# Kernel tuning notes

Measured on AMD Instinct MI355X. Metric: run time of the kernel, lower is better.

Reference implementation:

```python
"""One inference step of a 2-layer hybrid decoder trunk (YOCO-style dual path).

Layer pattern (DEPTH layers, N_A = DEPTH // 2 pooling layers, then N_B = DEPTH - N_A MLA layers):
  A layer : h += pool_scale * GroupLinear(causal multi-scale mean pool(u) - u),  u = RMSNorm(h)
  B layer : h += MLA(RMSNorm(h)) attending to ONE shared compressed latent + rotary key,
            computed once from the stream after the last A layer (incl. its MLP and PLE add)
  every layer then: h += W2 relu(W1 RMSNorm(h))^2 ;  h += sigmoid(RMSNorm(h) Wg) * (p[i] Wp)
  final RMSNorm.

Inputs:
  x_prompt (BATCH, SEQ, D_MODEL), x_sample (DEC_BATCH, DEC_SEQ, D_MODEL)
  p_prompt (DEPTH, BATCH, SEQ, PLE_DIM), p_sample (DEPTH, DEC_BATCH, DEC_SEQ, PLE_DIM)
  state_pool (N_A, DEC_BATCH, POOL_BUF, D_MODEL): last POOL_BUF normalised pooling inputs
  cache_latent (N_POOL_PAGES, PAGE_SIZE, KV_RANK), cache_krope (N_POOL_PAGES, PAGE_SIZE, QK_ROPE): paged
  page_table (DEC_BATCH, PAST_LEN // PAGE_SIZE) int32, then the weights.

Returns the tuple
  (y_prompt (BATCH, SEQ, D_MODEL),
   y_sample (DEC_BATCH, DEC_SEQ, D_MODEL),
   pool_prompt (N_A, BATCH, POOL_BUF, D_MODEL),
   pool_sample (N_A, DEC_BATCH, POOL_BUF, D_MODEL),
   latent_prompt (BATCH, SEQ, KV_RANK), krope_prompt (BATCH, SEQ, QK_ROPE),
   latent_sample (DEC_BATCH, DEC_SEQ, KV_RANK), krope_sample (DEC_BATCH, DEC_SEQ, QK_ROPE))
"""
import math
import jax, jax.numpy as jnp
from jax import lax

D_MODEL = 1024
BATCH = 2
SEQ = 8192
DEPTH = 2
DEC_BATCH = 128
DEC_SEQ = 8
PAST_LEN = 8192
PAGE_SIZE = 128

N_A = DEPTH // 2
N_B = DEPTH - N_A
POOL_WINDOWS = (2, 4, 8, 16)
POOL_GROUPS = 4
POOL_GC = D_MODEL // POOL_GROUPS
POOL_BUF = max(POOL_WINDOWS) - 1
N_HEADS = D_MODEL // 128
Q_RANK = 3 * D_MODEL // 8
KV_RANK = D_MODEL // 4
QK_NOPE = 128
QK_ROPE = 64
V_DIM = 128
SM_SCALE = 1.0 / math.sqrt(QK_NOPE + QK_ROPE)
ROPE_THETA = 10000.0
D_FF = 4 * D_MODEL
PLE_DIM = 256
Q_BLOCK = 128
NORM_EPS = 1e-6
NEG_INF = -1e30


def _rmsnorm(x, g):
    xf = x.astype(jnp.float32)
    y = xf * lax.rsqrt(jnp.mean(xf * xf, axis=-1, keepdims=True) + NORM_EPS)
    return (y * g.astype(jnp.float32)).astype(x.dtype)


def _rope(x, pos):
    half = x.shape[-1] // 2
    inv_freq = jnp.power(ROPE_THETA, -jnp.arange(half, dtype=jnp.float32) / half)
    ang = pos.astype(jnp.float32)[:, None] * inv_freq[None, :]
    cos = jnp.cos(ang)[:, None, :]
    sin = jnp.sin(ang)[:, None, :]
    xf = x.astype(jnp.float32)
    x1, x2 = xf[..., :half], xf[..., half:]
    return jnp.concatenate([x1 * cos - x2 * sin, x2 * cos + x1 * sin], axis=-1).astype(x.dtype)


def _pool_mixer(u, buf, start_pos, w_grp, scale):
    T = u.shape[1]
    u_ext = jnp.concatenate([buf.astype(u.dtype), u], axis=1)
    cs = jnp.cumsum(u_ext.astype(jnp.float32), axis=1)
    cs = jnp.concatenate([jnp.zeros_like(cs[:, :1]), cs], axis=1)
    end = cs[:, POOL_BUF + 1:POOL_BUF + 1 + T]
    pos = start_pos + jnp.arange(T)
    uf = u.astype(jnp.float32)
    diffs = []
    for g, w in enumerate(POOL_WINDOWS):
        sl = slice(g * POOL_GC, (g + 1) * POOL_GC)
        win = end[..., sl] - cs[:, POOL_BUF + 1 - w:POOL_BUF + 1 - w + T, sl]
        cnt = jnp.minimum(pos + 1, w).astype(jnp.float32)[None, :, None]
        diffs.append(win / cnt - uf[..., sl])
    d = jnp.stack(diffs, axis=2).astype(u.dtype)
    mixed = jnp.einsum('btgc,gcd->btgd', d, w_grp).reshape(u.shape)
    return mixed * scale, u_ext[:, -POOL_BUF:]


def _shared_kv(h, pos, norm_kv, w_dkv, kv_norm):
    ckr = _rmsnorm(h, norm_kv) @ w_dkv
    c = _rmsnorm(ckr[..., :KV_RANK], kv_norm)
    kr = _rope(ckr[..., KV_RANK:][:, :, None, :], pos)[:, :, 0, :]
    return c, kr


def _mla_queries(u, pos, w_dq, q_norm, w_uq, w_uk):
    cq = _rmsnorm(u @ w_dq, q_norm)
    q = jnp.einsum('btr,rhe->bthe', cq, w_uq)
    q_lat = jnp.einsum('bthn,rhn->bthr', q[..., :QK_NOPE], w_uk)
    return q_lat, _rope(q[..., QK_NOPE:], pos)


def _latent_attend(q_lat, q_rope, parts):
    scores = []
    for c, kr, mask in parts:
        s = (jnp.einsum('bqhr,bkr->bhqk', q_lat, c)
             + jnp.einsum('bqhe,bke->bhqk', q_rope, kr)).astype(jnp.float32) * SM_SCALE
        if mask is not None:
            s = jnp.where(mask, s, NEG_INF)
        scores.append(s)
    probs = jax.nn.softmax(jnp.concatenate(scores, axis=-1), axis=-1)
    outs = []
    off = 0
    for c, _, _ in parts:
        n = c.shape[1]
        outs.append(jnp.einsum('bhqk,bkr->bqhr', probs[..., off:off + n].astype(c.dtype), c))
        off += n
    return sum(outs[1:], outs[0])


def _prompt_attention(q_lat, q_rope, c, kr):
    b, S = q_lat.shape[:2]
    nb = S // Q_BLOCK
    k_pos = jnp.arange(S)

    def blk(args):
        ql, qr, qpos = args
        mask = k_pos[None, :] <= qpos[:, None]
        return _latent_attend(ql, qr, [(c, kr, mask)])

    def split(a):
        return jnp.moveaxis(a.reshape((b, nb, Q_BLOCK) + a.shape[2:]), 1, 0)

    out = lax.map(blk, (split(q_lat), split(q_rope), k_pos.reshape(nb, Q_BLOCK)))
    return jnp.moveaxis(out, 0, 1).reshape((b, S) + out.shape[3:])


def _trunk(x, p, pool_state, past_c, past_kr, start_pos, w):
    T = x.shape[1]
    pos = start_pos + jnp.arange(T)
    h = x
    new_pool = []
    c = kr = None
    for i in range(DEPTH):
        u = _rmsnorm(h, w['norm_mix'][i])
        if i < N_A:
            mix, buf = _pool_mixer(u, pool_state[i], start_pos, w['pool_w'][i], w['pool_scale'][i])
            new_pool.append(buf)
        else:
            j = i - N_A
            q_lat, q_rope = _mla_queries(u, pos, w['w_dq'][j], w['q_norm'][j], w['w_uq'][j], w['w_uk'])
            if past_c is None:
                att = _prompt_attention(q_lat, q_rope, c, kr)
            else:
                causal = jnp.arange(T)[None, :] <= jnp.arange(T)[:, None]
                att = _latent_attend(q_lat, q_rope, [(past_c, past_kr, None), (c, kr, causal)])
            o = jnp.einsum('bqhr,rhv->bqhv', att, w['w_uv'])
            mix = jnp.einsum('bqhv,hvd->bqd', o, w['w_o'][j])
        h = h + mix
        a = jax.nn.relu(_rmsnorm(h, w['norm_mlp'][i]) @ w['w_up'][i])
        h = h + (a * a) @ w['w_down'][i]
        gate = jax.nn.sigmoid(_rmsnorm(h, w['norm_ple'][i]) @ w['w_ple_gate'][i])
        h = h + gate * (p[i] @ w['w_ple_proj'][i])
        if i == N_A - 1:
            c, kr = _shared_kv(h, pos, w['norm_kv'], w['w_dkv'], w['kv_norm'])
    return _rmsnorm(h, w['norm_final']), jnp.stack(new_pool), c, kr


def setup_inputs(seed: int = 0) -> dict:
    key = jax.random.key(seed)
    ks = iter(jax.random.split(key, 40))
    f32 = jnp.float32

    def nrm(shape, scale=1.0):
        return jax.random.normal(next(ks), shape, f32) * scale

    def gain(shape):
        return 1.0 + 0.1 * nrm(shape)

    n_pages = PAST_LEN // PAGE_SIZE
    n_pool = (DEC_BATCH * n_pages * 5) // 4
    page_table = jax.random.permutation(next(ks), n_pool)[:DEC_BATCH * n_pages]
    page_table = page_table.reshape(DEC_BATCH, n_pages).astype(jnp.int32)
    return {
        'x_prompt': nrm((BATCH, SEQ, D_MODEL)),
        'x_sample': nrm((DEC_BATCH, DEC_SEQ, D_MODEL)),
        'p_prompt': nrm((DEPTH, BATCH, SEQ, PLE_DIM)),
        'p_sample': nrm((DEPTH, DEC_BATCH, DEC_SEQ, PLE_DIM)),
        'state_pool': nrm((N_A, DEC_BATCH, POOL_BUF, D_MODEL)),
        'cache_latent': nrm((n_pool, PAGE_SIZE, KV_RANK)),
        'cache_krope': nrm((n_pool, PAGE_SIZE, QK_ROPE)),
        'page_table': page_table,
        'norm_mix': gain((DEPTH, D_MODEL)),
        'norm_mlp': gain((DEPTH, D_MODEL)),
        'norm_ple': gain((DEPTH, D_MODEL)),
        'pool_w': nrm((N_A, POOL_GROUPS, POOL_GC, POOL_GC), POOL_GC ** -0.5),
        'pool_scale': gain((N_A, D_MODEL)),
        'norm_kv': gain((D_MODEL,)),
        'w_dkv': nrm((D_MODEL, KV_RANK + QK_ROPE), D_MODEL ** -0.5),
        'kv_norm': gain((KV_RANK,)),
        'w_uk': nrm((KV_RANK, N_HEADS, QK_NOPE), KV_RANK ** -0.5),
        'w_uv': nrm((KV_RANK, N_HEADS, V_DIM), KV_RANK ** -0.5),
        'w_dq': nrm((N_B, D_MODEL, Q_RANK), D_MODEL ** -0.5),
        'q_norm': gain((N_B, Q_RANK)),
        'w_uq': nrm((N_B, Q_RANK, N_HEADS, QK_NOPE + QK_ROPE), Q_RANK ** -0.5),
        'w_o': nrm((N_B, N_HEADS, V_DIM, D_MODEL), (N_HEADS * V_DIM) ** -0.5),
        'w_up': nrm((DEPTH, D_MODEL, D_FF), D_MODEL ** -0.5),
        'w_down': nrm((DEPTH, D_FF, D_MODEL), D_FF ** -0.5),
        'w_ple_gate': nrm((DEPTH, D_MODEL, D_MODEL), D_MODEL ** -0.5),
        'w_ple_proj': nrm((DEPTH, PLE_DIM, D_MODEL), PLE_DIM ** -0.5),
        'norm_final': gain((D_MODEL,)),
    }


def reference(x_prompt, x_sample, p_prompt, p_sample, state_pool, cache_latent, cache_krope, page_table,
              norm_mix, norm_mlp, norm_ple, pool_w, pool_scale, norm_kv, w_dkv, kv_norm, w_uk, w_uv,
              w_dq, q_norm, w_uq, w_o, w_up, w_down, w_ple_gate, w_ple_proj, norm_final):
    w = dict(norm_mix=norm_mix, norm_mlp=norm_mlp, norm_ple=norm_ple, pool_w=pool_w,
             pool_scale=pool_scale, norm_kv=norm_kv, w_dkv=w_dkv, kv_norm=kv_norm, w_uk=w_uk,
             w_uv=w_uv, w_dq=w_dq, q_norm=q_norm, w_uq=w_uq, w_o=w_o, w_up=w_up, w_down=w_down,
             w_ple_gate=w_ple_gate, w_ple_proj=w_ple_proj, norm_final=norm_final)
    zero_pool = jnp.zeros((N_A, x_prompt.shape[0], POOL_BUF, D_MODEL), x_prompt.dtype)
    y_prompt, pool_prompt, latent_prompt, krope_prompt = _trunk(
        x_prompt, p_prompt, zero_pool, None, None, 0, w)
    b = page_table.shape[0]
    n_past = page_table.shape[1] * PAGE_SIZE
    past_c = cache_latent[page_table].reshape(b, n_past, KV_RANK)
    past_kr = cache_krope[page_table].reshape(b, n_past, QK_ROPE)
    y_sample, pool_sample, latent_sample, krope_sample = _trunk(
        x_sample, p_sample, state_pool, past_c, past_kr, PAST_LEN, w)
    return (y_prompt, y_sample, pool_prompt, pool_sample, latent_prompt, krope_prompt, latent_sample, krope_sample)
```

## Files before the change

### kernel.hip

```cpp
#include <hip/hip_runtime.h>
#include <cstdio>
#include <cstdint>

#ifndef MK_N_LAUNCHES
#define MK_N_LAUNCHES 1
#endif

#define GAS __attribute__((address_space(1)))
#define LAS __attribute__((address_space(3)))
typedef unsigned short bf16_t;
typedef short bf16x8 __attribute__((ext_vector_type(8)));
typedef float f32x4 __attribute__((ext_vector_type(4)));
typedef float f32x16 __attribute__((ext_vector_type(16)));
typedef unsigned u32x2 __attribute__((ext_vector_type(2)));
typedef unsigned u32x4 __attribute__((ext_vector_type(4)));

constexpr int D = 1024, FF = 4096, PLE = 256, SEQ = 8192, NBATCH = 2, DB = 128, DS = 8;
constexpr int MP = NBATCH * SEQ;
constexpr int MS = DB * DS;
constexpr int M = MP + MS;
constexpr int KVR = 256, ROPE = 64, QR = 384, NH = 8, NOPE = 128, VD = 128, QH = NOPE + ROPE;
constexpr int NDKVQ = 768;
constexpr int PAST = 8192, PAGE = 128, NPG = PAST / PAGE;
constexpr float EPS = 1e-6f;
// ... 510 lines not shown
        float w0 = __builtin_amdgcn_exp2f(m0 - mx), w1 = __builtin_amdgcn_exp2f(m1 - mx); const float inv = 1.0f / (w0 * l0 + w1 * l1); w0 *= inv; w1 *= inv;
        const float* p0 = parto + ((size_t)(b * 2 + 0) * 64 + q) * 128 + v; const float* p1 = parto + ((size_t)(b * 2 + 1) * 64 + q) * 128 + v;
        return pack8v(*(const f32x4*)p0 * w0 + *(const f32x4*)p1 * w1, *(const f32x4*)(p0 + 4) * w0 + *(const f32x4*)(p1 + 4) * w1); } };
template <int NCT, int NCG, class Epi, class ALoad>
__device__ __forceinline__ void sg_gemm_l(LAS unsigned char* lds, const ALoad& AL, int apn256, const bf16_t* __restrict__ Bt, int K, int unit, const Epi& E, int tid, int wave, int lane) {
    constexpr int KS = 8 / NCG, W = NCG * NCT * 16, G4 = W / 4;
    static_assert(KS * 64 * W * 4 <= RING_BYTES, "sg_gemm reduction buffer");
    const int mt = unit >> 4, ntile = unit & 15, m0 = mt * 64, n0 = ntile * W;
    const int cg = wave % NCG, kp = wave / NCG, fr = lane & 15, fq = lane >> 4;
    const int Kw = K / KS;
    const int arow = m0 + fr, acol = (n0 >> 8) * apn256 + kp * Kw + 8 * fq;
    const bf16_t* bp = Bt + (size_t)(n0 + cg * NCT * 16 + fr) * K + kp * Kw + 8 * fq;
    f32x4 acc[4][NCT];
#pragma unroll
    for (int m = 0; m < 4; ++m)
#pragma unroll
        for (int n = 0; n < NCT; ++n) acc[m][n] = (f32x4){0.f, 0.f, 0.f, 0.f};
#pragma unroll 4
    for (int kk = 0; kk < Kw; kk += 32) {
        bf16x8 af[4], bfr[NCT];
#pragma unroll
        for (int m = 0; m < 4; ++m) af[m] = AL(arow + 16 * m, acol + kk);
#pragma unroll
        for (int n = 0; n < NCT; ++n) bfr[n] = *(const bf16x8*)(bp + (size_t)(16 * n) * K + kk);
#pragma unroll
        for (int m = 0; m < 4; ++m)
#pragma unroll
            for (int n = 0; n < NCT; ++n) acc[m][n] = __builtin_amdgcn_mfma_f32_16x16x32_bf16(bfr[n], af[m], acc[m][n], 0, 0, 0);
    }
    LAS float* red = (LAS float*)lds;
#pragma unroll
    for (int m = 0; m < 4; ++m)
#pragma unroll
        for (int n = 0; n < NCT; ++n) { const int row = 16 * m + fr, c4 = (cg * NCT * 16 + 16 * n) / 4 + fq;
            *(LAS f32x4*)(red + (size_t)(kp * 64 + row) * W + 4 * (c4 ^ (row & 3))) = acc[m][n]; }
    __syncthreads();
    for (int it = tid; it < 64 * G4; it += 512) {
        const int row = it / G4, c4 = it % G4;
        f32x4 v = *(const LAS f32x4*)(red + (size_t)row * W + 4 * (c4 ^ (row & 3)));
#pragma unroll
        for (int p = 1; p < KS; ++p) v += *(const LAS f32x4*)(red + (size_t)(p * 64 + row) * W + 4 * (c4 ^ (row & 3)));
        if constexpr (Epi::WHOLE_TILE) *(LAS f32x4*)(red + (size_t)row * W + 4 * (c4 ^ (row & 3))) = v;
        else E(MP + m0 + row, n0 + 4 * c4, v, ntile);
    }
    if constexpr (Epi::WHOLE_TILE) {
        __syncthreads();
        for (int it = tid; it < 64 * G4; it += 512) { const int row = it / G4, c4 = it % G4; E.tile(MP + m0 + row, n0, c4, red + (size_t)row * W, row & 3); }
    }
    __syncthreads();
}
template <int NCT, int NCG, class Epi>
__device__ __forceinline__ void sg_gemm(LAS unsigned char* lds, const bf16_t* __restrict__ A, int lda, int apn256, const bf16_t* __restrict__ Bt, int K, int unit, const Epi& E, int tid, int wave, int lane) {
    const SgALoadBf AL{A, lda}; sg_gemm_l<NCT, NCG>(lds, AL, apn256, Bt, K, unit, E, tid, wave, lane);
}
__device__ __forceinline__ float row_rstd16(const float* ssq, int row) {
    const f32x4* s = (const f32x4*)(ssq + (size_t)row * 16); const f32x4 a = s[0], b = s[1], c = s[2], d = s[3];
    const float t = ((a.x + a.y) + (a.z + a.w)) + ((b.x + b.y) + (b.z + b.w)) + ((c.x + c.y) + (c.z + c.w)) + ((d.x + d.y) + (d.z + d.w));
    return 1.0f / sqrtf(t * (1.0f / 1024.0f) + EPS);
}
template <int MODE> struct SgH {
    static constexpr bool WHOLE_TILE = false;
    const float* xs; const float* scale; const float* ssq_in; const bf16_t* proj; const bf16_t* hb_in; bf16_t* hb; float* ssq_out;
    __device__ __forceinline__ void operator()(int row, int col, f32x4 a, int ntile) const {
        const f32x4 bs = (MODE == 0) ? *(const f32x4*)(xs + (size_t)(row - MP) * D + col) : unpk4(*(const u32x2*)(hb_in + (size_t)row * D + col));
        f32x4 o;
        if (MODE == 0) o = bs + *(const f32x4*)(scale + col) * a;
        else if (MODE == 1) o = bs + a;
        else { const float r = row_rstd16(ssq_in, row); const f32x4 pj = unpk4(*(const u32x2*)(proj + (size_t)row * D + col));
            f32x4 gt; gt.x = 1.0f / (1.0f + __expf(-r * a.x)); gt.y = 1.0f / (1.0f + __expf(-r * a.y)); gt.z = 1.0f / (1.0f + __expf(-r * a.z)); gt.w = 1.0f / (1.0f + __expf(-r * a.w));
            o = bs + gt * pj; }
        u32x2 w; w.x = pk2(o.x, o.y); w.y = pk2(o.z, o.w);
        *(u32x2*)(hb + (size_t)row * D + col) = w;
        float sq = (o.x * o.x + o.y * o.y) + (o.z * o.z + o.w * o.w);
        sq += __shfl_xor(sq, 1); sq += __shfl_xor(sq, 2); sq += __shfl_xor(sq, 4); sq += __shfl_xor(sq, 8);
        if ((col & 63) == 0) ssq_out[(size_t)row * 16 + ntile] = sq;
    }
};
struct SgUp {
    static constexpr bool WHOLE_TILE = false;
    const float* ssq_in; bf16_t* abuf;
    __device__ __forceinline__ void operator()(int row, int col, f32x4 a, int) const {
        const float r = row_rstd16(ssq_in, row); a = a * r;
        a.x = fmaxf(a.x, 0.f); a.y = fmaxf(a.y, 0.f); a.z = fmaxf(a.z, 0.f); a.w = fmaxf(a.w, 0.f);
        u32x2 w; w.x = pk2(a.x * a.x, a.y * a.y); w.y = pk2(a.z * a.z, a.w * a.w);
        *(u32x2*)(abuf + (size_t)row * FF + col) = w;
    }
};
template <int MODE> struct SgF32 {
    static constexpr bool WHOLE_TILE = false;
    float* C; int ldc; const float* aux;
    __device__ __forceinline__ void operator()(int row, int col, f32x4 a, int) const {
        const float r = (MODE == 1) ? row_rstd16(aux, row) : (MODE == 2 ? aux[row] : 1.0f);
        *(f32x4*)(C + (size_t)row * ldc + col) = a * r;
    }
};
struct SgBf {
    static constexpr bool WHOLE_TILE = false;
    bf16_t* C; int ldc;
    __device__ __forceinline__ void operator()(int row, int col, f32x4 a, int) const { u32x2 w; w.x = pk2(a.x, a.y); w.y = pk2(a.z, a.w); *(u32x2*)(C + (size_t)row * ldc + col) = w; }
};
struct SgQ {
    static constexpr bool WHOLE_TILE = true;
    const float* rstdq; const float* cs; bf16_t* qbuf; bf16_t* qs;
    __device__ __forceinline__ void operator()(int, int, f32x4, int) const {}
    __device__ __forceinline__ void tile(int row, int n0, int c4, const LAS float* trow, int sw) const {
        const int c = n0 + 4 * c4, hh = c / QH, e = c - hh * QH; const float r = rstdq[row];
// ... 192 lines not shown
        qa_[(ks) & 3] = ((ks) < 16) ? *(const LAS bf16x8*)(qil + 32 * (ks)) : *(const LAS bf16x8*)(qrl + 32 * ((ks) - 16)); } while (0)
#define SA_VLD(dst, vt) do { const LAS unsigned char* vb_ = kb_ + ((vt) >> 2) * 16384 + 8192 * kb; \
        const int c0_ = 4 * ((vt) & 3) + 2 * vsub + (p_ >> 1); \
        const int blo_ = 256 * (4 * gg + q_) + 16 * (c0_ ^ ((q_ << 2) | gg)) + 8 * (p_ & 1); \
        const int bhi_ = 256 * (4 * gg + q_ + 8) + 16 * (c0_ ^ ((q_ << 2) | (gg + 2))) + 8 * (p_ & 1); \
        _Pragma("unroll") for (int s2 = 0; s2 < 2; ++s2) { \
            const s16x4 lo_ = __builtin_amdgcn_ds_read_tr16_b64_v4i16((LAS s16x4*)(vb_ + blo_ + 4096 * s2)); \
            const s16x4 hi_ = __builtin_amdgcn_ds_read_tr16_b64_v4i16((LAS s16x4*)(vb_ + bhi_ + 4096 * s2)); \
            dst[s2] = (bf16x8){lo_[0], lo_[1], lo_[2], lo_[3], hi_[0], hi_[1], hi_[2], hi_[3]}; } } while (0)
#define SA_VMM(src, vt) do { _Pragma("unroll") for (int s2 = 0; s2 < 2; ++s2) O[vt] = __builtin_amdgcn_mfma_f32_32x32x16_bf16(src[s2], pf[s2], O[vt], 0, 0, 0); } while (0)
#define SA_COMPUTE(j, bufo) do { \
        const LAS unsigned char* kb_ = lds + (bufo); \
        f32x16 S0; \
        _Pragma("unroll") for (int i = 0; i < 16; ++i) S0[i] = 0.f; \
        int r32v = r32; asm volatile("" : "+v"(r32v)); \
        const int x_ = ((r32v & 3) << 2) | ((r32v >> 2) & 3); \
        const int krow = 256 * (r32v + 32 * kb) + 16 * ((g ^ x_) & 1), krope = SA_KR + (r32v + 32 * kb) * 144 + g * 16; \
        const LAS unsigned char* qrl = lds + SA_QR + (32 * qt + r32v) * 144 + g * 16; const LAS unsigned char* qil = lds + SA_QI + (32 * qt + r32v) * SA_QI_PITCH + g * 16; \
        bf16x8 ka_[4], qa_[4]; \
        SA_KLD(0); SA_KLD(1); SA_KLD(2); \
        _Pragma("unroll") for (int ks = 0; ks < 20; ++ks) { \
            if (ks + 3 < 20) SA_KLD(ks + 3); \
            __builtin_amdgcn_sched_barrier(0); \
            S0 = __builtin_amdgcn_mfma_f32_32x32x16_bf16(ka_[ks & 3], qa_[ks & 3], S0, 0, 0, 0); \
            __builtin_amdgcn_sched_barrier(0); } \
        if ((j) == 64) { const int tok = (32 * qt + r32) >> 3; asm volatile("" ::: "memory"); \
            _Pragma("unroll") for (int i = 0; i < 16; ++i) { const int key = 32 * kb + crow(i, g); if (key > tok || key >= DS) S0[i] = -1e30f; } } \
        float mx = S0[0]; \
        _Pragma("unroll") for (int i = 1; i < 16; ++i) mx = fmaxf(mx, S0[i]); \
        mx = fmaxf(mx, __shfl_xor(mx, 32)) * CEXP; \
        if (__any(mx > mrun + 11.5f)) { const float mnew = fmaxf(mrun, mx), alpha = __builtin_amdgcn_exp2f(mrun - mnew); mrun = mnew; lrun *= alpha; \
            _Pragma("unroll") for (int vt = 0; vt < 8; ++vt) _Pragma("unroll") for (int i = 0; i < 16; ++i) O[vt][i] *= alpha; } \
        int lnv = lane; asm volatile("" : "+v"(lnv)); \
        const int li = lnv & 15, q_ = li >> 2, p_ = li & 3, vsub = (lnv >> 4) & 1, gg = lnv >> 5; \
        bf16x8 fa_[2], fb_[2]; \
        SA_VLD(fa_, 0); SA_VLD(fb_, 1);                        \
        float ps = 0.f; \
        _Pragma("unroll") for (int i = 0; i < 16; ++i) { S0[i] = __builtin_amdgcn_exp2f(S0[i] * CEXP - mrun); ps += S0[i]; } \
        lrun += ps; \
        bf16x8 pf[2]; \
        { float tmp[8]; \
          _Pragma("unroll") for (int s2 = 0; s2 < 2; ++s2) { \
            _Pragma("unroll") for (int i = 0; i < 8; ++i) tmp[i] = S0[8 * s2 + i]; \
            pf[s2] = pack8(tmp); } } \
        __builtin_amdgcn_sched_barrier(0); \
        SA_VMM(fa_, 0); __builtin_amdgcn_sched_barrier(0); SA_VLD(fa_, 2); __builtin_amdgcn_sched_barrier(0); \
        SA_VMM(fb_, 1); __builtin_amdgcn_sched_barrier(0); SA_VLD(fb_, 3); __builtin_amdgcn_sched_barrier(0); \
        SA_VMM(fa_, 2); __builtin_amdgcn_sched_barrier(0); SA_VLD(fa_, 4); __builtin_amdgcn_sched_barrier(0); \
        SA_VMM(fb_, 3); __builtin_amdgcn_sched_barrier(0); SA_VLD(fb_, 5); __builtin_amdgcn_sched_barrier(0); \
        SA_VMM(fa_, 4); __builtin_amdgcn_sched_barrier(0); SA_VLD(fa_, 6); __builtin_amdgcn_sched_barrier(0); \
        SA_VMM(fb_, 5); __builtin_amdgcn_sched_barrier(0); SA_VLD(fb_, 7); __builtin_amdgcn_sched_barrier(0); \
        SA_VMM(fa_, 6); __builtin_amdgcn_sched_barrier(0); \
        SA_VMM(fb_, 7); } while (0)
#define SA_LOADER(j, SX, SY, bufn) do { \
        if ((j) + 1 < 64) { SA_WRITE(SX, bufn, 0); if (2 * (j) + 6 < 128) SA_LOAD(SX, 2 * (j) + 6); SA_WRITE(SY, bufn, 1); if (2 * (j) + 7 < 128) SA_LOAD(SY, 2 * (j) + 7); } \
        else if ((j) + 1 == 64 && half == 1) { \
            const char* cbn = (const char*)((const bf16_t*)(ws + WS_CB) + (size_t)(MP + b * DS) * KVR); const char* krn = (const char*)((const bf16_t*)(ws + WS_KRBS) + (size_t)(b * DS) * ROPE); \
            const int lz_ = tid - 256; \
            _Pragma("unroll") for (int hh = 0; hh < 2; ++hh) { \
                _Pragma("unroll") for (int e = 0; e < 4; ++e) { const int key = ((lz_ + 256 * e) >> 5) + 32 * hh; u32x4 z = {0u, 0u, 0u, 0u}; if (key < DS) z = *(const u32x4*)(cbn + (glb[e] >> 1)); *(LAS u32x4*)(lds + (bufn) + llb[e][hh]) = z; } \
                { const int key = (lz_ >> 3) + 32 * hh; u32x4 z = {0u, 0u, 0u, 0u}; if (key < DS) z = *(const u32x4*)(krn + (grb >> 1)); *(LAS u32x4*)(lds + (bufn) + lrb[hh]) = z; } } } } while (0)
#define SA_BAR() do { asm volatile("s_waitcnt lgkmcnt(0)" ::: "memory"); __builtin_amdgcn_s_barrier(); asm volatile("" ::: "memory"); } while (0)
    float* ml = (float*)(ws + WS_ML) + (size_t)(b * 2 + half) * 64 * 2;
    if (is_cmp) {
        SA_BAR();
        f32x16 O[8];
#pragma unroll
        for (int vt = 0; vt < 8; ++vt)
#pragma unroll
            for (int i = 0; i < 16; ++i) O[vt][i] = 0.f;
        float mrun = -1e30f, lrun = 0.f;
        int bo = 0;
        for (int j = 0; j < 64; ++j) {
            SA_COMPUTE(j, bo);
            bo = SA_BUF - bo;
            SA_BAR();
        }
        if (half == 1) { SA_COMPUTE(64, bo); SA_BAR(); }
        LAS float* xo = (LAS float*)(lds + qt * 32768); LAS float* xm = (LAS float*)(lds + 65536 + qt * 512);
        if (kb == 1) { xm[2 * lane] = mrun; xm[2 * lane + 1] = lrun;
#pragma unroll
            for (int vt = 0; vt < 8; ++vt)
#pragma unroll
                for (int i = 0; i < 16; ++i) xo[(vt * 16 + i) * 64 + lane] = O[vt][i]; }
        SA_BAR();
        if (kb == 0) {
            const float m1 = xm[2 * lane], l1 = xm[2 * lane + 1], mm = fmaxf(mrun, m1);
            const float a0 = __builtin_amdgcn_exp2f(mrun - mm), a1 = __builtin_amdgcn_exp2f(m1 - mm);
            const float ll = lrun * a0 + l1 * a1, lt = ll + __shfl_xor(ll, 32);
            const int q = 32 * qt + r32;
            if (g == 0) { ml[q * 2] = mm; ml[q * 2 + 1] = lt; }
#pragma unroll
            for (int vt = 0; vt < 8; ++vt) {
                float o[16];
#pragma unroll
                for (int i = 0; i < 16; ++i) o[i] = O[vt][i] * a0 + xo[(vt * 16 + i) * 64 + lane] * a1;
#pragma unroll
                for (int jq = 0; jq < 4; ++jq) { u32x2 w; w.x = pk2(o[4 * jq], o[4 * jq + 1]); w.y = pk2(o[4 * jq + 2], o[4 * jq + 3]);
                    *(LAS u32x2*)(lds + SA_OI + q * SA_QI_PITCH + (32 * vt + 8 * jq + 4 * g) * 2) = w; }
            }
        }
    } else {
        unsigned glb[4], llb[4][2], grb, lrb[2];
        { const int lz_ = tid - 256;
#pragma unroll
          for (int e = 0; e < 4; ++e) { const int gi = lz_ + 256 * e, key = gi >> 5, cg = gi & 31; glb[e] = (unsigned)(key * KVR + cg * 8) * 4u;
#pragma unroll
              for (int hh = 0; hh < 2; ++hh) llb[e][hh] = (unsigned)((cg >> 4) * 16384 + sa_off(key + 32 * hh, cg & 15)); }
          grb = (unsigned)((lz_ >> 3) * ROPE + (lz_ & 7) * 8) * 4u;
#pragma unroll
          for (int hh = 0; hh < 2; ++hh) lrb[hh] = (unsigned)(SA_KR + ((lz_ >> 3) + 32 * hh) * 144 + (lz_ & 7) * 16); }
        f32x4 s0[10], s1[10], s2[10], s3[10];
        SA_LOAD(s0, 0); SA_LOAD(s1, 1); SA_LOAD(s2, 2); SA_LOAD(s3, 3);
        SA_WRITE(s0, 0, 0); SA_LOAD(s0, 4); SA_WRITE(s1, 0, 1); SA_LOAD(s1, 5);
        SA_BAR();
        for (int j = 0; j < 64; j += 2) {
            SA_LOADER(j, s2, s3, SA_BUF);
            SA_BAR();
            SA_LOADER(j + 1, s0, s1, 0);
            SA_BAR();
        }
        if (half == 1) SA_BAR();
        SA_BAR();
    }
#undef SA_BAR
#undef SA_LOAD
#undef SA_WRITE
#undef SA_COMPUTE
#undef SA_KLD
#undef SA_VLD
#undef SA_VMM
#undef SA_LOADER

    float* parto = (float*)(ws + WS_PART) + (size_t)(b * 2 + half) * 64 * 128;
    __syncthreads();
    { bf16x8 ao[16];
#pragma unroll
      for (int ks = 0; ks < 16; ++ks) { u32x4 z = {0u, 0u, 0u, 0u}; if (r32 < DS) z = *(const LAS u32x4*)(lds + SA_OI + (r32 * 8 + wave) * SA_QI_PITCH + (16 * ks + 8 * g) * 2); ao[ks] = __builtin_bit_cast(bf16x8, z); }
      const bf16_t* wv = (const bf16_t*)(ws + WS_WUVP) + (size_t)(wave * VD + r32) * KVR + 8 * g;
#pragma unroll 2
      for (int nt = 0; nt < 4; ++nt) {
          f32x16 acc;
#pragma unroll
          for (int i = 0; i < 16; ++i) acc[i] = 0.f;
#pragma unroll
          for (int ks = 0; ks < 16; ++ks) acc = __builtin_amdgcn_mfma_f32_32x32x16_bf16(ao[ks], *(const bf16x8*)(wv + (size_t)(32 * nt) * KVR + 16 * ks), acc, 0, 0, 0);
#pragma unroll
          for (int i = 0; i < 4; ++i) parto[(size_t)((i + 4 * g) * 8 + wave) * 128 + 32 * nt + r32] = acc[i];
      } }
}

template <int W>
__device__ __forceinline__ void pool_chunk(const float* __restrict__ xr, int rvb, f32x4 gn, int col, int t0, bf16_t* __restrict__ drow) {
    f32x4 ring[W - 1]; f32x4 sum = {0.f, 0.f, 0.f, 0.f};
#pragma unroll
    for (int i = W - 1; i >= 1; --i) { f32x4 u = {0.f, 0.f, 0.f, 0.f};
        if (t0 - i >= 0) u = *(const f32x4*)(xr - (size_t)i * D + col) * __builtin_bit_cast(float, __builtin_amdgcn_readlane(rvb, 15 - i));
        ring[(W - 1 - i) % (W - 1)] = u; sum += u; }
#pragma unroll
    for (int r = 0; r < 16; ++r) {
        const f32x4 u = *(const f32x4*)(xr + (size_t)r * D + col) * __builtin_bit_cast(float, __builtin_amdgcn_readlane(rvb, 15 + r));
        sum += u;
        const int t = t0 + r; const float icnt = 1.0f / (float)((t + 1) < W ? (t + 1) : W);
        const f32x4 dd = (sum * icnt - u) * gn;
        u32x2 o; o.x = pk2(dd.x, dd.y); o.y = pk2(dd.z, dd.w);
        *(u32x2*)(drow + (size_t)r * D + col) = o;
        sum -= ring[r % (W - 1)]; ring[r % (W - 1)] = u;
    }
}
constexpr int NPH = 17;
__global__ void __launch_bounds__(512, 2) yoco_fwd(Params P) {
    extern __shared__ __attribute__((aligned(16))) unsigned char lds_raw[];
    LAS unsigned char* lds = (LAS unsigned char*)lds_raw;
    volatile LAS unsigned* MISC = (volatile LAS unsigned*)(lds + MISC_OFF);
    const int tid = threadIdx.x, lane = tid & 63, wave = __builtin_amdgcn_readfirstlane(tid >> 6);
    const int G = gridDim.x; const int bx = blockIdx.x; const int vcu = (G % 8 == 0) ? (bx % 8) * (G / 8) + bx / 8 : bx;
    unsigned char* ws = P.ws; float* out = P.out;
    for (int u = tid; u < 64; u += 512) MISC[u] = 0u;
    __syncthreads();
    XcdBarrier bar; bar.bar = (unsigned*)(ws + WS_CTL) + CW_BAR; bar.x = 0; bar.st = nullptr;
    if (MK_N_LAUNCHES == 1) bar = xcd_barrier_post((unsigned*)(ws + WS_CTL) + CW_BAR, MISC + 8);
    const int lo = P.ph_lo, hi = P.ph_hi;
#ifndef PH_MASK
#define PH_MASK 0xFFFFFFFFu
#endif
// ... 56 lines not shown
        for (int i = gtid; i < 256 * 1024 / 8; i += NGT) { const f32x4 a = *(const f32x4*)(P.in[I_WUK] + (size_t)i * 8), c = *(const f32x4*)(P.in[I_WUK] + (size_t)i * 8 + 4); *(bf16x8*)(wukb + (size_t)i * 8) = pack8v(a, c); }
        for (int i = gtid; i < NPOS * 32; i += NGT) { const int pos = i >> 5, f = i & 31; const double inv = exp2(-(double)f * (13.287712379549449 / 32.0)); const double ang = (double)pos * inv;
            double sn, cn; sincos(ang, &sn, &cn); cs[(size_t)pos * 64 + f] = (float)cn; cs[(size_t)pos * 64 + 32 + f] = (float)sn; }
        for (int i = gtid; i < 2 * M * PLE / 8; i += NGT) { const int li = i / (M * PLE / 8), r8 = i % (M * PLE / 8); const size_t e = (size_t)r8 * 8; const int row = (int)(e / PLE), c = (int)(e % PLE);
            const float* src = row < MP ? P.in[I_PP] + ((size_t)li * MP + row) * PLE + c : P.in[I_PS] + ((size_t)li * MS + (row - MP)) * PLE + c;
            *(bf16x8*)(pb + ((size_t)li * M + row) * PLE + c) = pack8v(*(const f32x4*)src, *(const f32x4*)(src + 4)); }
        for (int row0 = gw; row0 < M; row0 += 2 * NGW) {
            f32x4 v[2][4];
#pragma unroll
            for (int rr = 0; rr < 2; ++rr) { const int row = row0 + rr * NGW; if (row < M) { const float* xr = row < MP ? P.in[I_XP] + (size_t)row * D : P.in[I_XS] + (size_t)(row - MP) * D;
#pragma unroll
                for (int j = 0; j < 4; ++j) v[rr][j] = ((const f32x4*)xr)[lane + 64 * j]; } }
#pragma unroll
            for (int rr = 0; rr < 2; ++rr) { const int row = row0 + rr * NGW; if (row < M) {
                float s = 0.f;
#pragma unroll
                for (int j = 0; j < 4; ++j) s += (v[rr][j].x * v[rr][j].x + v[rr][j].y * v[rr][j].y) + (v[rr][j].z * v[rr][j].z + v[rr][j].w * v[rr][j].w);
                const float rstd = 1.0f / sqrtf(wave_sum(s) * (1.0f / D) + EPS);
                if (lane == 0) rstd0[row] = rstd;
                float* po = nullptr;
                if (row < MP) { const int b = row >> 13, t = row & (SEQ - 1); if (t >= SEQ - 15) po = out + O_PP + ((size_t)b * 15 + (t - (SEQ - 15))) * D; }
                else { const int rs_ = row - MP, b = rs_ >> 3, t = rs_ & 7; po = out + O_PS + ((size_t)b * 15 + 7 + t) * D; }
                if (po) {
#pragma unroll
                    for (int j = 0; j < 4; ++j) { const f32x4 gn = ((const f32x4*)P.in[I_NMIX])[lane + 64 * j]; ((f32x4*)po)[lane + 64 * j] = v[rr][j] * rstd * gn; } }
            } }
        }
        for (int i = gtid; i < DB * 7 * D / 4; i += NGT) { const int b = i / (7 * D / 4), r = (i / (D / 4)) % 7, c = i % (D / 4);
            ((f32x4*)(out + O_PS + ((size_t)b * 15 + r) * D))[c] = ((const f32x4*)(P.in[I_SPOOL] + ((size_t)b * 15 + 8 + r) * D))[c]; }
    }
    SEAM2(0, 2);
    if (IN(2)) {
#ifndef SUBM
#define SUBM 7
#endif
        { SgH<0> E{P.in[I_XS], P.in[I_POOLSC], nullptr, nullptr, nullptr, hbA, ssq + 0 * SSQ_V};
          for (int u = vcu; u < 256; u += G) {
              const int mt = u >> 4, gq = (u & 15) >> 2, w = 2 << gq, col = 256 * gq + 4 * lane, bs = mt * 8 + wave;
              const float* sp = P.in[I_SPOOL] + (size_t)bs * 15 * D; const float* xs0 = P.in[I_XS] + (size_t)(bs * DS) * D;
              const float rv = (lane < DS) ? rstd0[MP + bs * DS + lane] : 0.f;
              const f32x4 gn = *(const f32x4*)(P.in[I_NMIX] + col);
#pragma unroll
              for (int t = 0; t < DS; ++t) {
                  const f32x4 u0 = *(const f32x4*)(xs0 + (size_t)t * D + col) * __shfl(rv, t); f32x4 sum = u0, hist = {0.f, 0.f, 0.f, 0.f};
#pragma unroll
                  for (int i = 1; i < 16; ++i) if (i < w) { const int tt = t - i;
                      if (tt >= 0) sum += *(const f32x4*)(xs0 + (size_t)tt * D + col) * __shfl(rv, tt >= 0 ? tt : 0);
                      else hist += *(const f32x4*)(sp + (size_t)(15 + tt) * D + col); }
                  const f32x4 dd = (sum * gn + hist) / (float)w - u0 * gn;
                  u32x2 o; o.x = pk2(dd.x, dd.y); o.y = pk2(dd.z, dd.w);
                  *(u32x2*)(dbuf + (size_t)(MP + bs * DS + t) * D + col) = o;
              }
              asm volatile("s_waitcnt vmcnt(0)" ::: "memory"); __syncthreads();
              sg_gemm<4, 1>(lds, dbuf + (size_t)MP * D, D, 256, wpool, 256, u, E, tid, wave, lane); } }
        { SgBf E{proj, D};
          for (int u = vcu; u < 256; u += G) sg_gemm<4, 1>(lds, pb + (size_t)MP * PLE, PLE, 0, wproj, PLE, u, E, tid, wave, lane); }
        { SgBf E{proj + (size_t)M * D, D};
          for (int u = vcu; u < 256; u += G) sg_gemm<4, 1>(lds, pb + (size_t)(M + MP) * PLE, PLE, 0, wproj + (size_t)PLE * D, PLE, u, E, tid, wave, lane); }
        if (SUBM & 1) { pg8::Gemm g{dbuf, wpool, MP, D, 256, D, 256}; pg8::StaticOrder S; S.init(MP, D, G, bx);
          {
            pg8::Unit uu;
            for (int i = 0; S.next(i, uu); ++i) {
#pragma unroll 1
                for (int cc = 0; cc < 2; ++cc) {
                    const int row0 = uu.pm * 256 + (2 * wave + cc) * 16, t0 = row0 & (SEQ - 1), col = 256 * uu.pn + 4 * lane;
                    const float rv = (lane < 31 && t0 - 15 + lane >= 0) ? rstd0[row0 - 15 + lane] : 0.f;
                    const int rvb = __builtin_bit_cast(int, rv);
                    const float* xr = P.in[I_XP] + (size_t)row0 * D; bf16_t* dr = dbuf + (size_t)row0 * D; const f32x4 gn = *(const f32x4*)(P.in[I_NMIX] + col);
                    if (uu.pn == 0) pool_chunk<2>(xr, rvb, gn, col, t0, dr); else if (uu.pn == 1) pool_chunk<4>(xr, rvb, gn, col, t0, dr);
                    else if (uu.pn == 2) pool_chunk<8>(xr, rvb, gn, col, t0, dr); else pool_chunk<16>(xr, rvb, gn, col, t0, dr);
                } }
            asm volatile("s_waitcnt vmcnt(0)" ::: "memory"); __syncthreads(); }
          EpiH<0> E{P.in[I_XP], P.in[I_XS], P.in[I_POOLSC], nullptr, nullptr, nullptr, hbA, ssq + 0 * SSQ_V};
          pg8::gemm_phase(lds, g, S, E); }
        if (SUBM & 2) { pg8::Gemm g{pb, wproj, MP, D, PLE, PLE, 0}; pg8::StaticOrder S; S.init(MP, D, G, bx);
          EpiBf E{proj, D};
          pg8::gemm_phase(lds, g, S, E); }
        if (SUBM & 4) { pg8::Gemm g{pb + (size_t)M * PLE, wproj + (size_t)PLE * D, MP, D, PLE, PLE, 0}; pg8::StaticOrder S; S.init(MP, D, G, bx);
          EpiBf E{proj + (size_t)M * D, D};
          pg8::gemm_phase(lds, g, S, E); }
    }
    SEAM(2);
    if (IN(3)) {
        { SgUp E{ssq + 0 * SSQ_V, abuf}; for (int u = vcu; u < 256; u += G) sg_gemm<4, 4>(lds, hbA + (size_t)MP * D, D, 0, wup, D, u, E, tid, wave, lane); }
        pg8::Gemm g{hbA, wup, MP, FF, D, D, 0}; pg8::StaticOrder S; S.init(MP, FF, G, bx); EpiUp E{ssq + 0 * SSQ_V, abuf}; pg8::gemm_phase(lds, g, S, E); }
    SEAM(3);
    if (IN(4)) {
        { SgH<1> E{nullptr, nullptr, nullptr, nullptr, hbA, hbB, ssq + 1 * SSQ_V}; for (int u = vcu; u < 256; u += G) sg_gemm<4, 1>(lds, abuf + (size_t)MP * FF, FF, 0, wdown, FF, u, E, tid, wave, lane); }
        pg8::Gemm g{abuf, wdown, MP, D, FF, FF, 0}; pg8::StaticOrder S; S.init(MP, D, G, bx);
        EpiH<1> E{nullptr, nullptr, nullptr, nullptr, nullptr, hbA, hbB, ssq + 1 * SSQ_V}; pg8::gemm_phase(lds, g, S, E); }
    SEAM(4);
    if (IN(5)) {
        { SgH<2> E{nullptr, nullptr, ssq + 1 * SSQ_V, proj, hbB, hbA, ssq + 2 * SSQ_V}; for (int u = vcu; u < 256; u += G) sg_gemm<4, 1>(lds, hbB + (size_t)MP * D, D, 0, wgate, D, u, E, tid, wave, lane); }
        pg8::Gemm g{hbB, wgate, MP, D, D, D, 0}; pg8::StaticOrder S; S.init(MP, D, G, bx);
        EpiH<2> E{nullptr, nullptr, nullptr, ssq + 1 * SSQ_V, proj, hbB, hbA, ssq + 2 * SSQ_V}; pg8::gemm_phase(lds, g, S, E); }
    SEAM(5);
    if (IN(6)) {
        pg8::Gemm g{hbA, wdkvq, M, NDKVQ, D, D, 0}; pg8::StaticOrder S; S.init(M, NDKVQ, G, bx); EpiDkvq E{ssq + 2 * SSQ_V, cs, craw, cb, cqb, ssqc, ssqq, out, kfull, krbs}; pg8::gemm_phase(lds, g, S, E); }
    SEAM2(6, 8);
    if (IN(8)) {
        if (SUBM & 1) { pg8::Gemm g{cqb, wuq, M, NH * QH, QR, QR, 0}; pg8::StaticOrder S; S.init(M, NH * QH, G, bx); EpiQ E{ssqq, cs, qbuf, qs}; pg8::gemm_phase(lds, g, S, E); }
        if (SUBM & 2) { pg8::Gemm g{cb, wukt, MP, 1024, KVR, KVR, 0}; pg8::StaticOrder S; S.init(MP, 1024, G, (bx + 128) % G); EpiKup E{kfull, ssqc}; pg8::gemm_phase(lds, g, S, E); }
        if (SUBM & 4) { pg8::Gemm g{wuvt, cb, 1024, MP, KVR, KVR, 0}; pg8::StaticOrder S; S.init(1024, MP, G, (bx + 128) % G); EpiVup E{vt, ssqc}; pg8::gemm_phase(lds, g, S, E); }
        { const f32x4 kvn = ((const f32x4*)P.in[I_KVN])[lane];
          for (int row0 = 2 * gw; row0 < M; row0 += 2 * NGW) {
              f32x4 c4[2], p4[2];
#pragma unroll
              for (int e = 0; e < 2; ++e) { c4[e] = ((const f32x4*)(craw + (size_t)(row0 + e) * KVR))[lane]; p4[e] = *(const f32x4*)(ssqc + (size_t)(row0 + e) * 4); }
#pragma unroll
              for (int e = 0; e < 2; ++e) { const int row = row0 + e; const bool isp = row < MP;
                  const float rc = 1.0f / sqrtf(((p4[e].x + p4[e].y) + (p4[e].z + p4[e].w)) * (1.0f / KVR) + EPS);
                  const f32x4 cn = c4[e] * rc * kvn;
                  float* lo_ = isp ? out + O_LP + (size_t)row * KVR : out + O_LS + (size_t)(row - MP) * KVR;
                  ((f32x4*)lo_)[lane] = cn;
                  if (!isp) { u32x2 o; o.x = pk2(cn.x, cn.y); o.y = pk2(cn.z, cn.w); ((u32x2*)(cb + (size_t)row * KVR))[lane] = o; } } } }
    }
    SEAM2(8, 10);
    if (IN(10)) {
        const bool sfirst = (bx >> 3) & 1;
        if (sfirst) for (int it = vcu; it < 2 * DB; it += G) sattn_item(P, it >> 1, it & 1, lds, tid, wave, lane);
        for (int u = vcu; u < 256; u += G) {
            const int bh = u >> 4, p = u & 15;
            attn_prompt_unit(qbuf, kfull, vt, obuf, bh >> 3, bh & 7, 31 - p, lds, tid, wave, lane);
            attn_prompt_unit(qbuf, kfull, vt, obuf, bh >> 3, bh & 7, p, lds, tid, wave, lane);
        }
        if (!sfirst) for (int it = vcu; it < 2 * DB; it += G) sattn_item(P, it >> 1, it & 1, lds, tid, wave, lane);
    }
    SEAM2(10, 12);
    if (IN(12)) {
        { SgH<1> E{nullptr, nullptr, nullptr, nullptr, hbA, hbB, ssq + 3 * SSQ_V}; const SgALoadComb AL{(const float*)(ws + WS_PART), (const float*)(ws + WS_ML)};
          for (int u = vcu; u < 256; u += G) sg_gemm_l<4, 1>(lds, AL, 0, wo, D, u, E, tid, wave, lane); }
        pg8::Gemm g{obuf, wo, MP, D, D, D, 0}; pg8::StaticOrder S; S.init(MP, D, G, bx);
        EpiH<1> E{nullptr, nullptr, nullptr, nullptr, nullptr, hbA, hbB, ssq + 3 * SSQ_V}; pg8::gemm_phase(lds, g, S, E); }
    SEAM(12);
    if (IN(13)) {
        { SgUp E{ssq + 3 * SSQ_V, abuf}; for (int u = vcu; u < 256; u += G) sg_gemm<4, 4>(lds, hbB + (size_t)MP * D, D, 0, wup + (size_t)FF * D, D, u, E, tid, wave, lane); }
        pg8::Gemm g{hbB, wup + (size_t)FF * D, MP, FF, D, D, 0}; pg8::StaticOrder S; S.init(MP, FF, G, bx); EpiUp E{ssq + 3 * SSQ_V, abuf}; pg8::gemm_phase(lds, g, S, E); }
    SEAM(13);
    if (IN(14)) {
        { SgH<1> E{nullptr, nullptr, nullptr, nullptr, hbB, hbA, ssq + 4 * SSQ_V}; for (int u = vcu; u < 256; u += G) sg_gemm<4, 1>(lds, abuf + (size_t)MP * FF, FF, 0, wdown + (size_t)FF * D, FF, u, E, tid, wave, lane); }
        pg8::Gemm g{abuf, wdown + (size_t)FF * D, MP, D, FF, FF, 0}; pg8::StaticOrder S; S.init(MP, D, G, bx);
        EpiH<1> E{nullptr, nullptr, nullptr, nullptr, nullptr, hbB, hbA, ssq + 4 * SSQ_V}; pg8::gemm_phase(lds, g, S, E); }
    SEAM(14);
    if (IN(15)) {
        { SgH<2> E{nullptr, nullptr, ssq + 4 * SSQ_V, proj + (size_t)M * D, hbA, hbB, ssq + 5 * SSQ_V}; for (int u = vcu; u < 256; u += G) sg_gemm<4, 1>(lds, hbA + (size_t)MP * D, D, 0, wgate + (size_t)D * D, D, u, E, tid, wave, lane); }
        pg8::Gemm g{hbA, wgate + (size_t)D * D, MP, D, D, D, 0}; pg8::StaticOrder S; S.init(MP, D, G, bx);
        EpiH<2> E{nullptr, nullptr, nullptr, ssq + 4 * SSQ_V, proj + (size_t)M * D, hbA, hbB, ssq + 5 * SSQ_V}; pg8::gemm_phase(lds, g, S, E); }
    SEAM(15);
    if (IN(16)) {
        f32x4 gn[4];
#pragma unroll
        for (int j = 0; j < 4; ++j) gn[j] = ((const f32x4*)P.in[I_NFIN])[lane + 64 * j];
        for (int row0 = 4 * gw; row0 < M; row0 += 4 * NGW) {
            u32x2 hv[4][4]; float sp[4];
#pragma unroll
            for (int e = 0; e < 4; ++e) { sp[e] = (lane < 16) ? ssq[5 * SSQ_V + (size_t)(row0 + e) * 16 + lane] : 0.f;
#pragma unroll
                for (int j = 0; j < 4; ++j) hv[e][j] = ((const u32x2*)(hbB + (size_t)(row0 + e) * D))[lane + 64 * j]; }
#pragma unroll
            for (int e = 0; e < 4; ++e) { const float rstd = 1.0f / sqrtf(wave_sum(sp[e]) * (1.0f / D) + EPS);
#pragma unroll
                for (int j = 0; j < 4; ++j) ((f32x4*)(out + O_Y + (size_t)(row0 + e) * D))[lane + 64 * j] = unpk4(hv[e][j]) * rstd * gn[j]; }
        }
    }
#undef IN
#undef SEAM
#undef SEAM2
#undef wpool
#undef wup
#undef wdown
#undef wgate
#undef wproj
#undef wdkvq
#undef wuq
#undef wukt
#undef wuvt
#undef wukb
#undef wo
#undef cs
#undef rstd0
#undef dbuf
#undef pb
#undef hbA
#undef hbB
#undef ssq
#undef abuf
#undef proj
#undef craw
#undef ssqc
#undef ssqq
#undef cb
#undef krbs
#undef cqb
#undef qbuf
#undef qs
#undef kfull
#undef vt
#undef obuf
// ... 28 lines not shown
```

Baseline: 1.645 ms.

## Add pipelined 64x64 sample-path GEMM and simplify sample-attention loader tail

```diff
diff --git a/kernel.hip b/kernel.hip
--- a/kernel.hip
+++ b/kernel.hip
@@ -586,6 +586,48 @@
 template <int NCT, int NCG, class Epi>
 __device__ __forceinline__ void sg_gemm(LAS unsigned char* lds, const bf16_t* __restrict__ A, int lda, int apn256, const bf16_t* __restrict__ Bt, int K, int unit, const Epi& E, int tid, int wave, int lane) {
     const SgALoadBf AL{A, lda}; sg_gemm_l<NCT, NCG>(lds, AL, apn256, Bt, K, unit, E, tid, wave, lane);
+}
+constexpr int SK_STG = 32768;
+template <class Epi>
+__device__ __forceinline__ void sk_gemm(LAS unsigned char* lds, const bf16_t* __restrict__ A, int lda, const bf16_t* __restrict__ Bt, int K, int m0, int n0, int ntile, const Epi& E, int tid, int wave, int lane) {
+    const int nk = K >> 7, fr = lane & 15, fq = lane >> 4, mi = wave >> 1, nh = wave & 1;
+    unsigned goA[2], goB[2];
+#pragma unroll
+    for (int e = 0; e < 2; ++e) { const int r = 4 * (wave + 8 * e) + (lane >> 4), c = (lane & 15) ^ (r & 15); goA[e] = (unsigned)(r * lda + c * 8) * 2u; goB[e] = (unsigned)(r * K + c * 8) * 2u; }
+    const unsigned ldsw = (unsigned)wave * 1024u;
+#define SK_STAGE(kc) do { const unsigned so_ = (unsigned)((kc) & 3) * SK_STG + ldsw; const size_t ko_ = (size_t)(kc) * 256; \
+        _Pragma("unroll") for (int e = 0; e < 2; ++e) { \
+            __builtin_amdgcn_global_load_lds((const unsigned*)((const char*)A + ko_ + goA[e]), (LAS unsigned*)(lds + so_ + e * 8192), 16, 0, 0); \
+            __builtin_amdgcn_global_load_lds((const unsigned*)((const char*)Bt + ko_ + goB[e]), (LAS unsigned*)(lds + so_ + 16384 + e * 8192), 16, 0, 0); } } while (0)
+    int co[4];
+#pragma unroll
+    for (int ks = 0; ks < 4; ++ks) co[ks] = ((4 * ks + fq) ^ fr) << 4;
+    const int aro = (16 * mi + fr) * 256, bro = 16384 + (32 * nh + fr) * 256;
+    f32x4 acc[2] = {(f32x4){0.f, 0.f, 0.f, 0.f}, (f32x4){0.f, 0.f, 0.f, 0.f}};
+    asm volatile("s_waitcnt vmcnt(0)" ::: "memory");
+    SK_STAGE(0); if (nk > 1) SK_STAGE(1); if (nk > 2) SK_STAGE(2);
+#pragma unroll 1
+    for (int kc = 0; kc < nk; ++kc) {
+        if (kc + 2 < nk) asm volatile("s_waitcnt vmcnt(8)" ::: "memory"); else if (kc + 1 < nk) asm volatile("s_waitcnt vmcnt(4)" ::: "memory"); else asm volatile("s_waitcnt vmcnt(0)" ::: "memory");
+        asm volatile("s_waitcnt lgkmcnt(0)" ::: "memory"); __builtin_amdgcn_s_barrier(); asm volatile("" ::: "memory");
+        if (kc + 3 < nk) SK_STAGE(kc + 3);
+        const LAS unsigned char* sp = lds + (kc & 3) * SK_STG;
+        bf16x8 af[4], b0[4], b1[4];
+#pragma unroll
+        for (int ks = 0; ks < 4; ++ks) { af[ks] = *(const LAS bf16x8*)(sp + aro + co[ks]); b0[ks] = *(const LAS bf16x8*)(sp + bro + co[ks]); b1[ks] = *(const LAS bf16x8*)(sp + bro + 4096 + co[ks]); }
+#pragma unroll
+        for (int ks = 0; ks < 4; ++ks) { acc[0] = __builtin_amdgcn_mfma_f32_16x16x32_bf16(b0[ks], af[ks], acc[0], 0, 0, 0); acc[1] = __builtin_amdgcn_mfma_f32_16x16x32_bf16(b1[ks], af[ks], acc[1], 0, 0, 0); }
+    }
+#undef SK_STAGE
+    asm volatile("s_waitcnt lgkmcnt(0)" ::: "memory"); __builtin_amdgcn_s_barrier(); asm volatile("" ::: "memory");
+    LAS float* red = (LAS float*)lds;
+    { const int row = 16 * mi + fr;
+#pragma unroll
+      for (int n = 0; n < 2; ++n) { const int c4 = 4 * (2 * nh + n) + fq; *(LAS f32x4*)(red + row * 64 + 4 * (c4 ^ (row & 3))) = acc[n]; } }
+    __syncthreads();
+#pragma unroll
+    for (int it = tid; it < 1024; it += 512) { const int row = it >> 4, c4 = it & 15; const f32x4 v = *(const LAS f32x4*)(red + row * 64 + 4 * (c4 ^ (row & 3))); E(MP + m0 + row, n0 + 4 * c4, v, ntile); }
+    __syncthreads();
 }
 __device__ __forceinline__ float row_rstd16(const float* ssq, int row) {
     const f32x4* s = (const f32x4*)(ssq + (size_t)row * 16); const f32x4 a = s[0], b = s[1], c = s[2], d = s[3];
@@ -884,9 +926,9 @@
         SA_VMM(fb_, 5); __builtin_amdgcn_sched_barrier(0); SA_VLD(fb_, 7); __builtin_amdgcn_sched_barrier(0); \
         SA_VMM(fa_, 6); __builtin_amdgcn_sched_barrier(0); \
         SA_VMM(fb_, 7); } while (0)
-#define SA_LOADER(j, SX, SY, bufn) do { \
-        if ((j) + 1 < 64) { SA_WRITE(SX, bufn, 0); if (2 * (j) + 6 < 128) SA_LOAD(SX, 2 * (j) + 6); SA_WRITE(SY, bufn, 1); if (2 * (j) + 7 < 128) SA_LOAD(SY, 2 * (j) + 7); } \
-        else if ((j) + 1 == 64 && half == 1) { \
+#define SA_LOADER(j, SX, SY, bufn) do { const int h0_ = 2 * (j) + 6 < 127 ? 2 * (j) + 6 : 127, h1_ = 2 * (j) + 7 < 127 ? 2 * (j) + 7 : 127; \
+        __builtin_amdgcn_sched_barrier(0); SA_WRITE(SX, bufn, 0); SA_LOAD(SX, h0_); __builtin_amdgcn_sched_barrier(0); SA_WRITE(SY, bufn, 1); SA_LOAD(SY, h1_); __builtin_amdgcn_sched_barrier(0); } while (0)
+#define SA_TAIL64(bufn) do { if (half == 1) { \
             const char* cbn = (const char*)((const bf16_t*)(ws + WS_CB) + (size_t)(MP + b * DS) * KVR); const char* krn = (const char*)((const bf16_t*)(ws + WS_KRBS) + (size_t)(b * DS) * ROPE); \
             const int lz_ = tid - 256; \
             _Pragma("unroll") for (int hh = 0; hh < 2; ++hh) { \
@@ -946,12 +988,16 @@
         SA_LOAD(s0, 0); SA_LOAD(s1, 1); SA_LOAD(s2, 2); SA_LOAD(s3, 3);
         SA_WRITE(s0, 0, 0); SA_LOAD(s0, 4); SA_WRITE(s1, 0, 1); SA_LOAD(s1, 5);
         SA_BAR();
-        for (int j = 0; j < 64; j += 2) {
+        for (int j = 0; j < 62; j += 2) {
             SA_LOADER(j, s2, s3, SA_BUF);
             SA_BAR();
             SA_LOADER(j + 1, s0, s1, 0);
             SA_BAR();
         }
+        SA_LOADER(62, s2, s3, SA_BUF);
+        SA_BAR();
+        SA_TAIL64(0);
+        SA_BAR();
         if (half == 1) SA_BAR();
         SA_BAR();
     }
@@ -963,6 +1009,7 @@
 #undef SA_VLD
 #undef SA_VMM
 #undef SA_LOADER
+#undef SA_TAIL64
 
     float* parto = (float*)(ws + WS_PART) + (size_t)(b * 2 + half) * 64 * 128;
     __syncthreads();
@@ -1125,11 +1172,11 @@
                   *(u32x2*)(dbuf + (size_t)(MP + bs * DS + t) * D + col) = o;
               }
               asm volatile("s_waitcnt vmcnt(0)" ::: "memory"); __syncthreads();
-              sg_gemm<4, 1>(lds, dbuf + (size_t)MP * D, D, 256, wpool, 256, u, E, tid, wave, lane); } }
+              sk_gemm(lds, dbuf + (size_t)(MP + 64 * mt) * D + 256 * gq, D, wpool + (size_t)(64 * (u & 15)) * 256, 256, 64 * mt, 64 * (u & 15), u & 15, E, tid, wave, lane); } }
         { SgBf E{proj, D};
-          for (int u = vcu; u < 256; u += G) sg_gemm<4, 1>(lds, pb + (size_t)MP * PLE, PLE, 0, wproj, PLE, u, E, tid, wave, lane); }
+          for (int u = vcu; u < 256; u += G) sk_gemm(lds, pb + (size_t)(MP + 64 * (u >> 4)) * PLE, PLE, wproj + (size_t)(64 * (u & 15)) * PLE, PLE, 64 * (u >> 4), 64 * (u & 15), u & 15, E, tid, wave, lane); }
         { SgBf E{proj + (size_t)M * D, D};
-          for (int u = vcu; u < 256; u += G) sg_gemm<4, 1>(lds, pb + (size_t)(M + MP) * PLE, PLE, 0, wproj + (size_t)PLE * D, PLE, u, E, tid, wave, lane); }
+          for (int u = vcu; u < 256; u += G) sk_gemm(lds, pb + (size_t)(M + MP + 64 * (u >> 4)) * PLE, PLE, wproj + (size_t)PLE * D + (size_t)(64 * (u & 15)) * PLE, PLE, 64 * (u >> 4), 64 * (u & 15), u & 15, E, tid, wave, lane); }
         if (SUBM & 1) { pg8::Gemm g{dbuf, wpool, MP, D, 256, D, 256}; pg8::StaticOrder S; S.init(MP, D, G, bx);
           {
             pg8::Unit uu;
@@ -1155,16 +1202,16 @@
     }
     SEAM(2);
     if (IN(3)) {
-        { SgUp E{ssq + 0 * SSQ_V, abuf}; for (int u = vcu; u < 256; u += G) sg_gemm<4, 4>(lds, hbA + (size_t)MP * D, D, 0, wup, D, u, E, tid, wave, lane); }
+        { SgUp E{ssq + 0 * SSQ_V, abuf}; for (int u = vcu; u < 1024; u += G) sk_gemm(lds, hbA + (size_t)(MP + 64 * (u & 15)) * D, D, wup + (size_t)(64 * (u >> 4)) * D, D, 64 * (u & 15), 64 * (u >> 4), 0, E, tid, wave, lane); }
         pg8::Gemm g{hbA, wup, MP, FF, D, D, 0}; pg8::StaticOrder S; S.init(MP, FF, G, bx); EpiUp E{ssq + 0 * SSQ_V, abuf}; pg8::gemm_phase(lds, g, S, E); }
     SEAM(3);
     if (IN(4)) {
-        { SgH<1> E{nullptr, nullptr, nullptr, nullptr, hbA, hbB, ssq + 1 * SSQ_V}; for (int u = vcu; u < 256; u += G) sg_gemm<4, 1>(lds, abuf + (size_t)MP * FF, FF, 0, wdown, FF, u, E, tid, wave, lane); }
+        { SgH<1> E{nullptr, nullptr, nullptr, nullptr, hbA, hbB, ssq + 1 * SSQ_V}; for (int u = vcu; u < 256; u += G) sk_gemm(lds, abuf + (size_t)(MP + 64 * (u >> 4)) * FF, FF, wdown + (size_t)(64 * (u & 15)) * FF, FF, 64 * (u >> 4), 64 * (u & 15), u & 15, E, tid, wave, lane); }
         pg8::Gemm g{abuf, wdown, MP, D, FF, FF, 0}; pg8::StaticOrder S; S.init(MP, D, G, bx);
         EpiH<1> E{nullptr, nullptr, nullptr, nullptr, nullptr, hbA, hbB, ssq + 1 * SSQ_V}; pg8::gemm_phase(lds, g, S, E); }
     SEAM(4);
     if (IN(5)) {
-        { SgH<2> E{nullptr, nullptr, ssq + 1 * SSQ_V, proj, hbB, hbA, ssq + 2 * SSQ_V}; for (int u = vcu; u < 256; u += G) sg_gemm<4, 1>(lds, hbB + (size_t)MP * D, D, 0, wgate, D, u, E, tid, wave, lane); }
+        { SgH<2> E{nullptr, nullptr, ssq + 1 * SSQ_V, proj, hbB, hbA, ssq + 2 * SSQ_V}; for (int u = vcu; u < 256; u += G) sk_gemm(lds, hbB + (size_t)(MP + 64 * (u >> 4)) * D, D, wgate + (size_t)(64 * (u & 15)) * D, D, 64 * (u >> 4), 64 * (u & 15), u & 15, E, tid, wave, lane); }
         pg8::Gemm g{hbB, wgate, MP, D, D, D, 0}; pg8::StaticOrder S; S.init(MP, D, G, bx);
         EpiH<2> E{nullptr, nullptr, nullptr, ssq + 1 * SSQ_V, proj, hbB, hbA, ssq + 2 * SSQ_V}; pg8::gemm_phase(lds, g, S, E); }
     SEAM(5);
@@ -1207,16 +1254,16 @@
         EpiH<1> E{nullptr, nullptr, nullptr, nullptr, nullptr, hbA, hbB, ssq + 3 * SSQ_V}; pg8::gemm_phase(lds, g, S, E); }
     SEAM(12);
     if (IN(13)) {
-        { SgUp E{ssq + 3 * SSQ_V, abuf}; for (int u = vcu; u < 256; u += G) sg_gemm<4, 4>(lds, hbB + (size_t)MP * D, D, 0, wup + (size_t)FF * D, D, u, E, tid, wave, lane); }
+        { SgUp E{ssq + 3 * SSQ_V, abuf}; for (int u = vcu; u < 1024; u += G) sk_gemm(lds, hbB + (size_t)(MP + 64 * (u & 15)) * D, D, wup + (size_t)FF * D + (size_t)(64 * (u >> 4)) * D, D, 64 * (u & 15), 64 * (u >> 4), 0, E, tid, wave, lane); }
         pg8::Gemm g{hbB, wup + (size_t)FF * D, MP, FF, D, D, 0}; pg8::StaticOrder S; S.init(MP, FF, G, bx); EpiUp E{ssq + 3 * SSQ_V, abuf}; pg8::gemm_phase(lds, g, S, E); }
     SEAM(13);
     if (IN(14)) {
-        { SgH<1> E{nullptr, nullptr, nullptr, nullptr, hbB, hbA, ssq + 4 * SSQ_V}; for (int u = vcu; u < 256; u += G) sg_gemm<4, 1>(lds, abuf + (size_t)MP * FF, FF, 0, wdown + (size_t)FF * D, FF, u, E, tid, wave, lane); }
+        { SgH<1> E{nullptr, nullptr, nullptr, nullptr, hbB, hbA, ssq + 4 * SSQ_V}; for (int u = vcu; u < 256; u += G) sk_gemm(lds, abuf + (size_t)(MP + 64 * (u >> 4)) * FF, FF, wdown + (size_t)FF * D + (size_t)(64 * (u & 15)) * FF, FF, 64 * (u >> 4), 64 * (u & 15), u & 15, E, tid, wave, lane); }
         pg8::Gemm g{abuf, wdown + (size_t)FF * D, MP, D, FF, FF, 0}; pg8::StaticOrder S; S.init(MP, D, G, bx);
         EpiH<1> E{nullptr, nullptr, nullptr, nullptr, nullptr, hbB, hbA, ssq + 4 * SSQ_V}; pg8::gemm_phase(lds, g, S, E); }
     SEAM(14);
     if (IN(15)) {
-        { SgH<2> E{nullptr, nullptr, ssq + 4 * SSQ_V, proj + (size_t)M * D, hbA, hbB, ssq + 5 * SSQ_V}; for (int u = vcu; u < 256; u += G) sg_gemm<4, 1>(lds, hbA + (size_t)MP * D, D, 0, wgate + (size_t)D * D, D, u, E, tid, wave, lane); }
+        { SgH<2> E{nullptr, nullptr, ssq + 4 * SSQ_V, proj + (size_t)M * D, hbA, hbB, ssq + 5 * SSQ_V}; for (int u = vcu; u < 256; u += G) sk_gemm(lds, hbA + (size_t)(MP + 64 * (u >> 4)) * D, D, wgate + (size_t)D * D + (size_t)(64 * (u & 15)) * D, D, 64 * (u >> 4), 64 * (u & 15), u & 15, E, tid, wave, lane); }
         pg8::Gemm g{hbA, wgate + (size_t)D * D, MP, D, D, D, 0}; pg8::StaticOrder S; S.init(MP, D, G, bx);
         EpiH<2> E{nullptr, nullptr, nullptr, ssq + 4 * SSQ_V, proj + (size_t)M * D, hbA, hbB, ssq + 5 * SSQ_V}; pg8::gemm_phase(lds, g, S, E); }
     SEAM(15);
```

Result: faster. 1.599 ms (-2.8%).
